# Optimization experiments

Measured on AMD Instinct MI355X. Metric: run time of the kernel, lower is better.

## Reference

```python
"""Hybrid bidirectional encoder trunk (DEPTH layers), applied to two request groups with shared weights.

Inputs:
  x_prompt (BATCH, SEQ, D_MODEL), x_sample (DEC_BATCH, DEC_SEQ, D_MODEL)
  c_prompt (BATCH, D_MODEL), c_sample (DEC_BATCH, D_MODEL)  per-sequence conditioning vectors
Outputs:
  (y_prompt (BATCH, SEQ, D_MODEL), y_sample (DEC_BATCH, DEC_SEQ, D_MODEL))

Every layer: half-step SwiGLU FFN -> token mixing -> half-step SwiGLU FFN (macaron),
each sub-layer wrapped in sandwich RMSNorm and adaLN shift/scale/gate from c.
Even layers mix with [A: chunked gMLP spatial gating | B: multi-scale centred pooling],
odd layers with [C: gated short convolution | D: 2-D Fourier mixing], each pair sharing
one combined input projection and one output projection.
"""
import functools
import jax, jax.numpy as jnp
from jax import lax
import numpy as np

D_MODEL = 1024
BATCH = 2
SEQ = 16384
DEPTH = 2
DEC_BATCH = 16
DEC_SEQ = 2048

D_FF = 2816
N_SUB = 3
N_MOD = 3
MIX_WIDTH = D_MODEL
CHUNK = 128
HEADS_A = 4
WIDTH_A = MIX_WIDTH // 2
DH_A = WIDTH_A // HEADS_A
GROUPS_B = 4
WIDTH_B = MIX_WIDTH - WIDTH_A
DH_B = WIDTH_B // GROUPS_B
POOL_WINDOWS = (2, 4, 8, 16)
WIDTH_C = MIX_WIDTH // 2
CONV_WIDTH = 3
GROUPS_D = 4
WIDTH_D = MIX_WIDTH - WIDTH_C
DH_D = WIDTH_D // GROUPS_D
IN_EVEN = 2 * WIDTH_A + WIDTH_B
IN_ODD = 3 * WIDTH_C + WIDTH_D
N_EVEN = (DEPTH + 1) // 2
N_ODD = DEPTH // 2
RMS_EPS = 1e-6
LN_EPS = 1e-5
ADA_SCALE = 0.25


def _rmsnorm(x, g):
    xf = x.astype(jnp.float32)
    y = xf * lax.rsqrt(jnp.mean(xf * xf, axis=-1, keepdims=True) + RMS_EPS)
    return (y * g.astype(jnp.float32)).astype(x.dtype)


def _layernorm(x, g, b):
    xf = x.astype(jnp.float32)
    mu = jnp.mean(xf, axis=-1, keepdims=True)
    var = jnp.mean(jnp.square(xf - mu), axis=-1, keepdims=True)
    y = (xf - mu) * lax.rsqrt(var + LN_EPS)
    return (y * g.astype(jnp.float32) + b.astype(jnp.float32)).astype(x.dtype)


def _swiglu(h, w_up, w_down):
    gate, up = jnp.split(h @ w_up, 2, axis=-1)
    return (jax.nn.silu(gate) * up) @ w_down


def _spatial_gating(u, v, ln_g, ln_b, w_s, b_s):
    b, s, _ = v.shape
    n = s // CHUNK
    vn = _layernorm(v, ln_g, ln_b).reshape(b, n, CHUNK, HEADS_A, DH_A)
    sv = jnp.einsum('hpq,bnqhd->bnphd', w_s, vn) + b_s.T[None, None, :, :, None]
    return u * sv.reshape(b, s, WIDTH_A)


def _multiscale_pool(z, w_pool, pool_scale):
    b, s, _ = z.shape
    zf = z.astype(jnp.float32)
    prefix = jnp.concatenate([jnp.zeros((b, 1, WIDTH_B), jnp.float32), jnp.cumsum(zf, axis=1)], axis=1)
    t = np.arange(s)
    outs = []
    for g, w in enumerate(POOL_WINDOWS):
        lo = np.clip(t - w // 2, 0, s)
        hi = np.clip(t + w // 2, 0, s)
        cnt = jnp.asarray((hi - lo).astype(np.float32))
        pg = prefix[..., g * DH_B:(g + 1) * DH_B]
        mean = (jnp.take(pg, jnp.asarray(hi), axis=1) - jnp.take(pg, jnp.asarray(lo), axis=1)) / cnt[None, :, None]
        outs.append(mean - zf[..., g * DH_B:(g + 1) * DH_B])
    d = jnp.stack(outs, axis=2).astype(z.dtype)
    y = jnp.einsum('bsgd,gde->bsge', d, w_pool) * pool_scale.reshape(GROUPS_B, DH_B)
    return y.reshape(b, s, WIDTH_B)


def _short_conv(c_gate, b_gate, xin, conv_w):
    z = c_gate * xin
    s = z.shape[1]
    pad = CONV_WIDTH // 2
    zp = jnp.pad(z, ((0, 0), (pad, CONV_WIDTH - 1 - pad), (0, 0)))
    conv = zp[:, 0:s] * conv_w[0]
    for k in range(1, CONV_WIDTH):
        conv = conv + zp[:, k:k + s] * conv_w[k]
    return b_gate * conv


def _fourier(z, fourier_g, fourier_w):
    b, s, _ = z.shape
    zg = _rmsnorm(z.reshape(b, s, GROUPS_D, DH_D), fourier_g)
    f = jnp.fft.fft2(zg.astype(jnp.float32), axes=(1, 3), norm='ortho').real.astype(z.dtype)
    y = jnp.einsum('bsgd,gde->bsge', f, fourier_w)
    return y.reshape(b, s, WIDTH_D)


def _mixer_even(h, w_in, ln_g, ln_b, w_s, b_s, w_pool, pool_scale, w_out):
    proj = h @ w_in
    u, v = jnp.split(jax.nn.gelu(proj[..., :2 * WIDTH_A], approximate=False), 2, axis=-1)
    ya = _spatial_gating(u, v, ln_g, ln_b, w_s, b_s)
    yb = _multiscale_pool(proj[..., 2 * WIDTH_A:], w_pool, pool_scale)
    return jnp.concatenate([ya, yb], axis=-1) @ w_out


def _mixer_odd(h, w_in, conv_w, fourier_g, fourier_w, w_out):
    proj = h @ w_in
    c_gate = proj[..., :WIDTH_C]
    b_gate = proj[..., WIDTH_C:2 * WIDTH_C]
    xin = proj[..., 2 * WIDTH_C:3 * WIDTH_C]
    yc = _short_conv(c_gate, b_gate, xin, conv_w)
    yd = _fourier(proj[..., 3 * WIDTH_C:], fourier_g, fourier_w)
    return jnp.concatenate([yc, yd], axis=-1) @ w_out


def _sublayer(x, mod_k, g_pre, g_post, fn, res_weight):
    shift, scale, gate = mod_k[:, 0, None], mod_k[:, 1, None], mod_k[:, 2, None]
    h = _rmsnorm(x, g_pre) * (1 + scale) + shift
    y = _rmsnorm(fn(h), g_post)
    return x + res_weight * (1 + gate) * y


def _trunk(x, c, ada_w, ada_b, norm_pre, norm_post, ffn1_w_up, ffn1_w_down, ffn2_w_up, ffn2_w_down,
           ev_w_in, ev_ln_g, ev_ln_b, ev_w_spatial, ev_b_spatial, ev_w_pool, ev_pool_scale, ev_w_out,
           od_w_in, od_conv_w, od_fourier_g, od_fourier_w, od_w_out):
    nb = c.shape[0]
    for l in range(DEPTH):
        mod = (jax.nn.silu(c) @ ada_w[l] + ada_b[l]).reshape(nb, N_SUB, N_MOD, D_MODEL)
        ffn1 = functools.partial(_swiglu, w_up=ffn1_w_up[l], w_down=ffn1_w_down[l])
        ffn2 = functools.partial(_swiglu, w_up=ffn2_w_up[l], w_down=ffn2_w_down[l])
        j = l // 2
        if l % 2 == 0:
            mixer = functools.partial(_mixer_even, w_in=ev_w_in[j], ln_g=ev_ln_g[j], ln_b=ev_ln_b[j],
                                      w_s=ev_w_spatial[j], b_s=ev_b_spatial[j], w_pool=ev_w_pool[j],
                                      pool_scale=ev_pool_scale[j], w_out=ev_w_out[j])
        else:
            mixer = functools.partial(_mixer_odd, w_in=od_w_in[j], conv_w=od_conv_w[j],
                                      fourier_g=od_fourier_g[j], fourier_w=od_fourier_w[j], w_out=od_w_out[j])
        x = _sublayer(x, mod[:, 0], norm_pre[l, 0], norm_post[l, 0], ffn1, 0.5)
        x = _sublayer(x, mod[:, 1], norm_pre[l, 1], norm_post[l, 1], mixer, 1.0)
        x = _sublayer(x, mod[:, 2], norm_pre[l, 2], norm_post[l, 2], ffn2, 0.5)
    return x


def setup_inputs(seed: int = 0) -> dict:
    key = jax.random.key(seed)
    ks = jax.random.split(key, 32)
    f32 = jnp.float32

    def nrm(k, shape, scale):
        return jax.random.normal(k, shape, f32) * scale

    d = D_MODEL
    return {
        'x_prompt': nrm(ks[0], (BATCH, SEQ, d), 1.0),
        'x_sample': nrm(ks[1], (DEC_BATCH, DEC_SEQ, d), 1.0),
        'c_prompt': nrm(ks[2], (BATCH, d), 1.0),
        'c_sample': nrm(ks[3], (DEC_BATCH, d), 1.0),
        'ada_w': nrm(ks[4], (DEPTH, d, N_SUB * N_MOD * d), ADA_SCALE * d ** -0.5),
        'ada_b': nrm(ks[5], (DEPTH, N_SUB * N_MOD * d), 0.02),
        'norm_pre': 1.0 + nrm(ks[6], (DEPTH, N_SUB, d), 0.1),
        'norm_post': 1.0 + nrm(ks[7], (DEPTH, N_SUB, d), 0.1),
        'ffn1_w_up': nrm(ks[8], (DEPTH, d, 2 * D_FF), d ** -0.5),
        'ffn1_w_down': nrm(ks[9], (DEPTH, D_FF, d), D_FF ** -0.5),
        'ffn2_w_up': nrm(ks[10], (DEPTH, d, 2 * D_FF), d ** -0.5),
        'ffn2_w_down': nrm(ks[11], (DEPTH, D_FF, d), D_FF ** -0.5),
        'ev_w_in': nrm(ks[12], (N_EVEN, d, IN_EVEN), d ** -0.5),
        'ev_ln_g': 1.0 + nrm(ks[13], (N_EVEN, WIDTH_A), 0.1),
        'ev_ln_b': nrm(ks[14], (N_EVEN, WIDTH_A), 0.02),
        'ev_w_spatial': nrm(ks[15], (N_EVEN, HEADS_A, CHUNK, CHUNK), CHUNK ** -0.5),
        'ev_b_spatial': 1.0 + nrm(ks[16], (N_EVEN, HEADS_A, CHUNK), 0.1),
        'ev_w_pool': nrm(ks[17], (N_EVEN, GROUPS_B, DH_B, DH_B), DH_B ** -0.5),
        'ev_pool_scale': 1.0 + nrm(ks[18], (N_EVEN, WIDTH_B), 0.1),
        'ev_w_out': nrm(ks[19], (N_EVEN, MIX_WIDTH, d), MIX_WIDTH ** -0.5),
        'od_w_in': nrm(ks[20], (N_ODD, d, IN_ODD), d ** -0.5),
        'od_conv_w': nrm(ks[21], (N_ODD, CONV_WIDTH, WIDTH_C), CONV_WIDTH ** -0.5),
        'od_fourier_g': 1.0 + nrm(ks[22], (N_ODD, GROUPS_D, DH_D), 0.1),
        'od_fourier_w': nrm(ks[23], (N_ODD, GROUPS_D, DH_D, DH_D), DH_D ** -0.5),
        'od_w_out': nrm(ks[24], (N_ODD, MIX_WIDTH, d), MIX_WIDTH ** -0.5),
    }


def reference(x_prompt, x_sample, c_prompt, c_sample, ada_w, ada_b, norm_pre, norm_post,
              ffn1_w_up, ffn1_w_down, ffn2_w_up, ffn2_w_down,
              ev_w_in, ev_ln_g, ev_ln_b, ev_w_spatial, ev_b_spatial, ev_w_pool, ev_pool_scale, ev_w_out,
              od_w_in, od_conv_w, od_fourier_g, od_fourier_w, od_w_out):
    y_prompt = _trunk(x_prompt, c_prompt, ada_w, ada_b, norm_pre, norm_post, ffn1_w_up, ffn1_w_down,
                      ffn2_w_up, ffn2_w_down, ev_w_in, ev_ln_g, ev_ln_b, ev_w_spatial, ev_b_spatial,
                      ev_w_pool, ev_pool_scale, ev_w_out, od_w_in, od_conv_w, od_fourier_g, od_fourier_w, od_w_out)
    y_sample = _trunk(x_sample, c_sample, ada_w, ada_b, norm_pre, norm_post, ffn1_w_up, ffn1_w_down,
                      ffn2_w_up, ffn2_w_down, ev_w_in, ev_ln_g, ev_ln_b, ev_w_spatial, ev_b_spatial,
                      ev_w_pool, ev_pool_scale, ev_w_out, od_w_in, od_conv_w, od_fourier_g, od_fourier_w, od_w_out)
    return (y_prompt, y_sample)
```

## Files before the change

### kernel.hip

```cpp
#include <hip/hip_runtime.h>
#include <hip/hip_cooperative_groups.h>
#include <cstdio>
namespace cg = cooperative_groups;
namespace pg8 {
#define PG8_LAS __attribute__((address_space(3)))
typedef unsigned short bf16_t;
typedef short bf16x8 __attribute__((ext_vector_type(8)));
typedef float f32x4 __attribute__((ext_vector_type(4)));
typedef unsigned u32x4 __attribute__((ext_vector_type(4)));
constexpr int BM = 256, BK = 64, HALF = 128, HTB = HALF * BK * 2  , STAGE_BYTES = 8 * HTB, NXCD = 8, WGM = 8;

__host__ __device__ __forceinline__ int lds_byte(int r, int c) { const int st = (r >> 4) * 2 + (c >> 5), rr = r & 15, cc = c & 31, ob = rr * 64 + cc * 2; return st * 1024 + (ob ^ (((ob >> 9) & 1) << 5)); }
__host__ __device__ __forceinline__ void stage_rc(int b, int& R, int& C) { const int st = b / 1024, sb = b % 1024, swz = sb ^ (((sb >> 9) & 1) << 5); R = (st >> 1) * 16 + swz / 64; C = (st & 1) * 32 + (swz % 64) / 2; }
__host__ __device__ __forceinline__ int perm32(int rho) { const int n = rho >> 4, i = rho & 15; return 8 * (i >> 2) + 4 * n + (i & 3); }

struct Unit { int pm, pn; };
struct Gemm { const bf16_t* A; const bf16_t* Bt; int M, N, K; };

struct StaticOrder {
    int nM, nN, nwg, G, c;
    __host__ __device__ void init(int M, int N, int G_, int c_) { nM = M / BM; nN = N / BM; nwg = nM * nN; G = G_; c = c_; }
    __host__ __device__ bool next(int i, Unit& u) const {
        const long L = (long)i * G + c; if (L >= nwg) return false;
        int wgid = (int)L; { const int q = nwg / NXCD, r = nwg % NXCD, xcd = wgid % NXCD, off = wgid / NXCD; wgid = (xcd < r ? xcd * (q + 1) : r * (q + 1) + (xcd - r) * q) + off; }
// ... 679 lines not shown
                a = a * rstd * g0 + b0; b = b * rstd * g1 + b1;
                u32x4 o; o.x = pk2(a[0], a[1]); o.y = pk2(a[2], a[3]); o.z = pk2(b[0], b[1]); o.w = pk2(b[2], b[3]);
                *(LAS u32x4*)(lds + q * PITCH + lane * 16) = o;
            }
        }
        __syncthreads();
        {
            const int h = wid >> 1, cw0 = wid * 64;
            for (int ph = 0; ph < 2; ++ph) {
                f32x4 acc[4][4];
#pragma unroll
                for (int a = 0; a < 4; ++a)
#pragma unroll
                    for (int b = 0; b < 4; ++b) acc[a][b] = (f32x4){0.f, 0.f, 0.f, 0.f};
#pragma unroll 1
                for (int kp = 0; kp < 2; ++kp) {
                    bf16x8 bw[2][4];
#pragma unroll
                    for (int k2 = 0; k2 < 2; ++k2)
#pragma unroll
                        for (int pt = 0; pt < 4; ++pt) bw[k2][pt] = *(const bf16x8*)(WSP + ((h * 128 + (ph * 4 + pt) * 16 + fr) * 128 + (kp * 2 + k2) * 32 + fq * 8));
#pragma unroll
                    for (int k2 = 0; k2 < 2; ++k2) {
                        const int ks = kp * 2 + k2;
                        bf16x8 af[4];
#pragma unroll
                        for (int ct = 0; ct < 4; ++ct) af[ct] = tr_frag(lds + (ks * 32 + fq * 8 + (fr >> 2)) * PITCH + (cw0 + ct * 16 + 4 * (fr & 3)) * 2, 4 * PITCH);
#pragma unroll
                        for (int ct = 0; ct < 4; ++ct)
#pragma unroll
                            for (int pt = 0; pt < 4; ++pt) acc[ct][pt] = mfma16(af[ct], bw[k2][pt], acc[ct][pt]);
                    }
                }
#pragma unroll
                for (int pt = 0; pt < 4; ++pt) {
                    const int pp = (ph * 4 + pt) * 16 + fr; const float bs = b_sp[h * 128 + pp];
#pragma unroll
                    for (int ct = 0; ct < 4; ++ct) {
                        const int c = cw0 + ct * 16 + fq * 4;
                        const u32x2 uw = *(const u32x2*)(PR + (tok0 + pp) * PRP + c);
                        u32x2 o; o.x = pk2(bf_lo(uw.x) * (acc[ct][pt][0] + bs), bf_hi(uw.x) * (acc[ct][pt][1] + bs)); o.y = pk2(bf_lo(uw.y) * (acc[ct][pt][2] + bs), bf_hi(uw.y) * (acc[ct][pt][3] + bs));
                        *(u32x2*)(YY + (tok0 + pp) * 1024 + c) = o;
                    }
                }
            }
        }
        {
            const int tl = wid * 16 + fr; const int pos = (int)(tok0 % (size_t)S) + tl;
            const int pos0 = (int)(tok0 % (size_t)S);
            PoolStage ps;
            pool_stage_load(ps, PR, WPT, tok0, pos0, S, 0, tid);
            __syncthreads();
            pool_stage_store(ps, lds, tid); pool_stage_load(ps, PR, WPT, tok0, pos0, S, 1, tid);
            __syncthreads();
            pool_compute<0>(lds, YY, pool_scale, tok0, tl, pos, S, fr, fq);
            __syncthreads();
            pool_stage_store(ps, lds, tid); pool_stage_load(ps, PR, WPT, tok0, pos0, S, 2, tid);
            __syncthreads();
            pool_compute<1>(lds, YY, pool_scale, tok0, tl, pos, S, fr, fq);
            __syncthreads();
            pool_stage_store(ps, lds, tid); pool_stage_load(ps, PR, WPT, tok0, pos0, S, 3, tid);
            __syncthreads();
            pool_compute<2>(lds, YY, pool_scale, tok0, tl, pos, S, fr, fq);
            __syncthreads();
            pool_stage_store(ps, lds, tid);
            __syncthreads();
            pool_compute<3>(lds, YY, pool_scale, tok0, tl, pos, S, fr, fq);
        }
        __syncthreads();
    }
}

DI void conv_part(const bf16_t* PR, bf16_t* YY, const float* conv_w, int S, int G, int wid, int lane) {
    const int gw = blockIdx.x * 8 + wid, NGW = G * 8;
    f32x4 w[3][2];
#pragma unroll
    for (int k = 0; k < 3; ++k) { w[k][0] = *(const f32x4*)(conv_w + k * 512 + lane * 8); w[k][1] = *(const f32x4*)(conv_w + k * 512 + lane * 8 + 4); }
#pragma unroll 4
    for (int r = gw; r < GROWS; r += NGW) {
        const int pos = r % S;
        const bf16_t* cz = PR + (size_t)r * PRP + lane * 8;
        const float m0 = (pos > 0) ? 1.0f : 0.0f, m2 = (pos < S - 1) ? 1.0f : 0.0f;
        const u32x4 c1 = *(const u32x4*)cz, c0 = *(const u32x4*)(cz - (pos > 0 ? PRP : 0)), c2 = *(const u32x4*)(cz + (pos < S - 1 ? PRP : 0)), bg = *(const u32x4*)(cz + 512);
        const f32x4 w00 = w[0][0] * m0, w01 = w[0][1] * m0, w20 = w[2][0] * m2, w21 = w[2][1] * m2;
        f32x4 a0 = (f32x4){bf_lo(c0.x), bf_hi(c0.x), bf_lo(c0.y), bf_hi(c0.y)} * w00 + (f32x4){bf_lo(c1.x), bf_hi(c1.x), bf_lo(c1.y), bf_hi(c1.y)} * w[1][0] + (f32x4){bf_lo(c2.x), bf_hi(c2.x), bf_lo(c2.y), bf_hi(c2.y)} * w20;
        f32x4 a1 = (f32x4){bf_lo(c0.z), bf_hi(c0.z), bf_lo(c0.w), bf_hi(c0.w)} * w01 + (f32x4){bf_lo(c1.z), bf_hi(c1.z), bf_lo(c1.w), bf_hi(c1.w)} * w[1][1] + (f32x4){bf_lo(c2.z), bf_hi(c2.z), bf_lo(c2.w), bf_hi(c2.w)} * w21;
        a0 = a0 * (f32x4){bf_lo(bg.x), bf_hi(bg.x), bf_lo(bg.y), bf_hi(bg.y)}; a1 = a1 * (f32x4){bf_lo(bg.z), bf_hi(bg.z), bf_lo(bg.w), bf_hi(bg.w)};
        u32x4 o; o.x = pk2(a0[0], a0[1]); o.y = pk2(a0[2], a0[3]); o.z = pk2(a1[0], a1[1]); o.w = pk2(a1[2], a1[3]);
        *(u32x4*)(YY + (size_t)r * 1024 + lane * 8) = o;
    }
}

template <int R, int QB>
DI void four_stage1(const bf16_t* PR, bf16_t* UB, const bf16_t* WF, const bf16_t* FCp, const bf16_t* FSp, const f32x2* TW, int nb, int G, int wid, int lane) {
    constexpr int NT = R / 16, KS = (R + 31) / 32, KW = KS * 32, S = R * 128, NQB = 128 / QB;
    const int fr = lane & 15, fq = lane >> 4, e0 = wid * 16;
    const int nunits = nb * 4 * NQB;
    for (int un = blockIdx.x; un < nunits; un += G) {
        const int q0 = (un % NQB) * QB, g = (un / NQB) & 3, b = un / (4 * NQB);
        bf16x8 wP[4], wQ[4];
#pragma unroll
        for (int ks = 0; ks < 4; ++ks) { wP[ks] = *(const bf16x8*)(WF + ((g * 256 + e0 + fr) * 128 + ks * 32 + fq * 8)); wQ[ks] = *(const bf16x8*)(WF + ((g * 256 + 128 + e0 + fr) * 128 + ks * 32 + fq * 8)); }
        unsigned pP[QB][NT][2], pQ[QB][NT][2];
#pragma unroll
        for (int rt = 0; rt < NT; ++rt) {
#pragma unroll
            for (int qi = 0; qi < QB; ++qi) {
                const size_t tok = (size_t)b * S + 128 * (rt * 16 + fr) + q0 + qi;
                const bf16_t* zp = PR + tok * PRP + 1024 + g * 128 + fq * 8;
                bf16x8 a[4]; float ss = 0.f;
#pragma unroll
                for (int ks = 0; ks < 4; ++ks) a[ks] = *(const bf16x8*)(zp + ks * 32);
#pragma unroll
                for (int ks = 0; ks < 4; ++ks)
#pragma unroll
                    for (int k = 0; k < 8; ++k) { const float f = __uint_as_float(((unsigned)(unsigned short)a[ks][k]) << 16); ss += f * f; }
                ss += __shfl_xor(ss, 16); ss += __shfl_xor(ss, 32);
                const float rs = rsqrtf(ss * (1.0f / 128.0f) + 1e-6f);
                f32x4 dP = (f32x4){0.f, 0.f, 0.f, 0.f}, dQ = dP;
#pragma unroll
                for (int ks = 0; ks < 4; ++ks) { dP = mfma16(a[ks], wP[ks], dP); dQ = mfma16(a[ks], wQ[ks], dQ); }
#pragma unroll
                for (int j = 0; j < 4; ++j) { const float sj = __shfl(rs, fq * 4 + j); dP[j] *= sj; dQ[j] *= sj; }
                pP[qi][rt][0] = pk2(dP[0], dP[1]); pP[qi][rt][1] = pk2(dP[2], dP[3]); pQ[qi][rt][0] = pk2(dQ[0], dQ[1]); pQ[qi][rt][1] = pk2(dQ[2], dQ[3]);
            }
            if ((rt & 3) == 3) asm volatile("" ::: "memory");
        }
#pragma unroll 2
        for (int k1t = 0; k1t < NT; ++k1t) {
            bf16x8 aC[KS], aS[KS];
#pragma unroll
            for (int s = 0; s < KS; ++s) { aC[s] = *(const bf16x8*)(FCp + ((k1t * 16 + fr) * KW + s * 32 + fq * 8)); aS[s] = *(const bf16x8*)(FSp + ((k1t * 16 + fr) * KW + s * 32 + fq * 8)); }
#pragma unroll
            for (int qi = 0; qi < QB; ++qi) {
                f32x4 Ur = (f32x4){0.f, 0.f, 0.f, 0.f}, V = Ur;
#pragma unroll
                for (int s = 0; s < KS; ++s) {
                    u32x4 bp, bq;
                    bp.x = pP[qi][2 * s][0]; bp.y = pP[qi][2 * s][1]; bq.x = pQ[qi][2 * s][0]; bq.y = pQ[qi][2 * s][1];
                    if (2 * s + 1 < NT) { bp.z = pP[qi][(2 * s + 1) % NT][0]; bp.w = pP[qi][(2 * s + 1) % NT][1]; bq.z = pQ[qi][(2 * s + 1) % NT][0]; bq.w = pQ[qi][(2 * s + 1) % NT][1]; }
                    else { bp.z = 0u; bp.w = 0u; bq.z = 0u; bq.w = 0u; }
                    const u32x4 bnq = bq ^ 0x80008000u;
                    const bf16x8 BP = __builtin_bit_cast(bf16x8, bp), BQ = __builtin_bit_cast(bf16x8, bq), BNQ = __builtin_bit_cast(bf16x8, bnq);
                    Ur = mfma16(aC[s], BP, Ur); Ur = mfma16(aS[s], BNQ, Ur); V = mfma16(aS[s], BP, V); V = mfma16(aC[s], BQ, V);
                }
                const int q = q0 + qi;
#pragma unroll
                for (int j = 0; j < 4; ++j) {
                    const int k1 = k1t * 16 + fq * 4 + j; const f32x2 tw = TW[q * R + k1];
                    const float upr = Ur[j] * tw.x - V[j] * tw.y, upi = -(V[j] * tw.x + Ur[j] * tw.y);
                    bf16_t* o = UB + ((((size_t)b * R + k1) * 2) * 128 + q) * 512 + g * 128 + e0 + fr;
                    o[0] = (bf16_t)f2bf(upr); o[(size_t)128 * 512] = (bf16_t)f2bf(upi);
                }
            }
        }
    }
}

DI void four_stage1_p(LAS unsigned char* lds, const bf16_t* PR, bf16_t* UB, const bf16_t* WF, const bf16_t* FCp, const bf16_t* FSp, const f32x2* TW, int nb, int G, int tid, int wid, int lane) {
    constexpr int R = 128, S = R * 128, PT = 272, TC_OFF = 0, TS_OFF = 128 * PT, Z_OFF = 256 * PT, TW_OFF = 384 * PT;
    const int fr = lane & 15, fq = lane >> 4, e0 = wid * 16;
    const int nunits = nb * 4 * 128;
    {
#pragma unroll
        for (int i = 0; i < 4; ++i) { const int idx = tid + NTHR * i; const u32x4 c = *(const u32x4*)(FCp + (idx >> 4) * 128 + (idx & 15) * 8), sn = *(const u32x4*)(FSp + (idx >> 4) * 128 + (idx & 15) * 8);
            *(LAS u32x4*)(lds + TC_OFF + (idx >> 4) * PT + (idx & 15) * 16) = c; *(LAS u32x4*)(lds + TS_OFF + (idx >> 4) * PT + (idx & 15) * 16) = sn; }
    }
    u32x4 zr[4]; u32x4 twr = (u32x4){0u, 0u, 0u, 0u};
    int un = blockIdx.x;
    if (un < nunits) { const int q = un & 127, g = (un >> 7) & 3, b = un >> 9;
#pragma unroll
        for (int i = 0; i < 4; ++i) { const int idx = tid + NTHR * i; zr[i] = *(const u32x4*)(PR + ((size_t)b * S + 128 * (idx >> 4) + q) * PRP + 1024 + g * 128 + (idx & 15) * 8); }
        if (tid < 64) twr = *(const u32x4*)((const float*)(TW + q * R) + tid * 4); }
    for (; un < nunits; un += G) {
        const int q = un & 127, g = (un >> 7) & 3, b = un >> 9;
        bf16x8 wP[4], wQ[4];
#pragma unroll
        for (int ks = 0; ks < 4; ++ks) { wP[ks] = *(const bf16x8*)(WF + ((g * 256 + e0 + fr) * 128 + ks * 32 + fq * 8)); wQ[ks] = *(const bf16x8*)(WF + ((g * 256 + 128 + e0 + fr) * 128 + ks * 32 + fq * 8)); }
        __syncthreads();
#pragma unroll
        for (int i = 0; i < 4; ++i) { const int idx = tid + NTHR * i; *(LAS u32x4*)(lds + Z_OFF + (idx >> 4) * PT + (idx & 15) * 16) = zr[i]; }
        if (tid < 64) *(LAS u32x4*)(lds + TW_OFF + tid * 16) = twr;
        { const int un2 = un + G;
          if (un2 < nunits) { const int q2 = un2 & 127, g2 = (un2 >> 7) & 3, b2 = un2 >> 9;
#pragma unroll
            for (int i = 0; i < 4; ++i) { const int idx = tid + NTHR * i; zr[i] = *(const u32x4*)(PR + ((size_t)b2 * S + 128 * (idx >> 4) + q2) * PRP + 1024 + g2 * 128 + (idx & 15) * 8); }
            if (tid < 64) twr = *(const u32x4*)((const float*)(TW + q2 * R) + tid * 4); } }
        __syncthreads();
        unsigned pP[8][2], pQ[8][2];
#pragma unroll
        for (int rt = 0; rt < 8; ++rt) {
            bf16x8 a[4]; float ss = 0.f;
#pragma unroll
            for (int ks = 0; ks < 4; ++ks) a[ks] = *(const LAS bf16x8*)(lds + Z_OFF + (rt * 16 + fr) * PT + (ks * 32 + fq * 8) * 2);
#pragma unroll
            for (int ks = 0; ks < 4; ++ks)
#pragma unroll
                for (int k = 0; k < 8; ++k) { const float f = __uint_as_float(((unsigned)(unsigned short)a[ks][k]) << 16); ss += f * f; }
            ss += __shfl_xor(ss, 16); ss += __shfl_xor(ss, 32);
            const float rs = rsqrtf(ss * (1.0f / 128.0f) + 1e-6f);
            f32x4 dP = (f32x4){0.f, 0.f, 0.f, 0.f}, dQ = dP;
#pragma unroll
            for (int ks = 0; ks < 4; ++ks) { dP = mfma16(a[ks], wP[ks], dP); dQ = mfma16(a[ks], wQ[ks], dQ); }
#pragma unroll
            for (int j = 0; j < 4; ++j) { const float sj = __shfl(rs, fq * 4 + j); dP[j] *= sj; dQ[j] *= sj; }
            pP[rt][0] = pk2(dP[0], dP[1]); pP[rt][1] = pk2(dP[2], dP[3]); pQ[rt][0] = pk2(dQ[0], dQ[1]); pQ[rt][1] = pk2(dQ[2], dQ[3]);
            if ((rt & 3) == 3) asm volatile("" ::: "memory");
        }
#pragma unroll 2
        for (int k1t = 0; k1t < 8; ++k1t) {
            bf16x8 aC[4], aS[4];
#pragma unroll
            for (int sx = 0; sx < 4; ++sx) { aC[sx] = *(const LAS bf16x8*)(lds + TC_OFF + (k1t * 16 + fr) * PT + (sx * 32 + fq * 8) * 2); aS[sx] = *(const LAS bf16x8*)(lds + TS_OFF + (k1t * 16 + fr) * PT + (sx * 32 + fq * 8) * 2); }
            const f32x4 twa = *(const LAS f32x4*)(lds + TW_OFF + (k1t * 16 + fq * 4) * 8), twb = *(const LAS f32x4*)(lds + TW_OFF + (k1t * 16 + fq * 4) * 8 + 16);
            f32x4 Ur = (f32x4){0.f, 0.f, 0.f, 0.f}, V = Ur;
#pragma unroll
            for (int sx = 0; sx < 4; ++sx) {
                u32x4 bp, bq;
                bp.x = pP[2 * sx][0]; bp.y = pP[2 * sx][1]; bq.x = pQ[2 * sx][0]; bq.y = pQ[2 * sx][1];
                bp.z = pP[2 * sx + 1][0]; bp.w = pP[2 * sx + 1][1]; bq.z = pQ[2 * sx + 1][0]; bq.w = pQ[2 * sx + 1][1];
                const u32x4 bnq = bq ^ 0x80008000u;
                const bf16x8 BP = __builtin_bit_cast(bf16x8, bp), BQ = __builtin_bit_cast(bf16x8, bq), BNQ = __builtin_bit_cast(bf16x8, bnq);
                Ur = mfma16(aC[sx], BP, Ur); Ur = mfma16(aS[sx], BNQ, Ur); V = mfma16(aS[sx], BP, V); V = mfma16(aC[sx], BQ, V);
            }
            const float tcs[4] = {twa[0], twa[2], twb[0], twb[2]}, tsn[4] = {twa[1], twa[3], twb[1], twb[3]};
#pragma unroll
            for (int j = 0; j < 4; ++j) {
                const int k1 = k1t * 16 + fq * 4 + j;
                const float upr = Ur[j] * tcs[j] - V[j] * tsn[j], upi = -(V[j] * tcs[j] + Ur[j] * tsn[j]);
                bf16_t* o = UB + ((((size_t)b * R + k1) * 2) * 128 + q) * 512 + g * 128 + e0 + fr;
                o[0] = (bf16_t)f2bf(upr); o[(size_t)128 * 512] = (bf16_t)f2bf(upi);
            }
        }
    }
    __syncthreads();
}

DI void four_stage1_s(LAS unsigned char* lds, const bf16_t* PR, bf16_t* UB, const bf16_t* WF, const bf16_t* FCp, const bf16_t* FSp, const f32x2* TW, int nb, int G, int tid, int wid, int lane) {
    constexpr int R = 16, S = R * 128, QB = 4, NQB = 32, PT = 272;
    const int fr = lane & 15, fq = lane >> 4, e0 = wid * 16;
    const int nunits = nb * 4 * NQB;
    const bool uniform = (G % 128) == 0;
    int un = blockIdx.x;
    if (un >= nunits) return;
    int q0 = (un % NQB) * QB, g = (un / NQB) & 3;
    bf16x8 wP[4], wQ[4], aC, aS; f32x4 twv[QB][2];
    u32x4 zr[2];
#define S1S_CONST() do { _Pragma("unroll") for (int ks = 0; ks < 4; ++ks) { wP[ks] = *(const bf16x8*)(WF + ((g * 256 + e0 + fr) * 128 + ks * 32 + fq * 8)); wQ[ks] = *(const bf16x8*)(WF + ((g * 256 + 128 + e0 + fr) * 128 + ks * 32 + fq * 8)); } \
        _Pragma("unroll") for (int qi = 0; qi < QB; ++qi) { const f32x4* tp = (const f32x4*)(TW + (q0 + qi) * R + fq * 4); twv[qi][0] = tp[0]; twv[qi][1] = tp[1]; } } while (0)
    aC = *(const bf16x8*)(FCp + (fr * 32 + fq * 8)); aS = *(const bf16x8*)(FSp + (fr * 32 + fq * 8));
    S1S_CONST();
    { const int b = un / (4 * NQB);
#pragma unroll
      for (int i = 0; i < 2; ++i) { const int idx = tid + NTHR * i, row = idx >> 4; zr[i] = *(const u32x4*)(PR + ((size_t)b * S + 128 * (row & 15) + q0 + (row >> 4)) * PRP + 1024 + g * 128 + (idx & 15) * 8); } }
    for (; un < nunits; un += G) {
        const int b = un / (4 * NQB);
        __syncthreads();
#pragma unroll
        for (int i = 0; i < 2; ++i) { const int idx = tid + NTHR * i; *(LAS u32x4*)(lds + (idx >> 4) * PT + (idx & 15) * 16) = zr[i]; }
        const int un2 = un + G; int q0n = q0, gn = g;
        if (un2 < nunits) { const int b2 = un2 / (4 * NQB); q0n = (un2 % NQB) * QB; gn = (un2 / NQB) & 3;
#pragma unroll
            for (int i = 0; i < 2; ++i) { const int idx = tid + NTHR * i, row = idx >> 4; zr[i] = *(const u32x4*)(PR + ((size_t)b2 * S + 128 * (row & 15) + q0n + (row >> 4)) * PRP + 1024 + gn * 128 + (idx & 15) * 8); } }
        __syncthreads();
#pragma unroll
        for (int qi = 0; qi < QB; ++qi) {
            bf16x8 a[4]; float ss = 0.f;
#pragma unroll
            for (int ks = 0; ks < 4; ++ks) a[ks] = *(const LAS bf16x8*)(lds + (qi * 16 + fr) * PT + (ks * 32 + fq * 8) * 2);
#pragma unroll
            for (int ks = 0; ks < 4; ++ks)
#pragma unroll
                for (int k = 0; k < 8; ++k) { const float f = __uint_as_float(((unsigned)(unsigned short)a[ks][k]) << 16); ss += f * f; }
            ss += __shfl_xor(ss, 16); ss += __shfl_xor(ss, 32);
            const float rs = rsqrtf(ss * (1.0f / 128.0f) + 1e-6f);
            f32x4 dP = (f32x4){0.f, 0.f, 0.f, 0.f}, dQ = dP;
#pragma unroll
            for (int ks = 0; ks < 4; ++ks) { dP = mfma16(a[ks], wP[ks], dP); dQ = mfma16(a[ks], wQ[ks], dQ); }
#pragma unroll
            for (int j = 0; j < 4; ++j) { const float sj = __shfl(rs, fq * 4 + j); dP[j] *= sj; dQ[j] *= sj; }
            u32x4 bp, bq; bp.x = pk2(dP[0], dP[1]); bp.y = pk2(dP[2], dP[3]); bp.z = 0u; bp.w = 0u; bq.x = pk2(dQ[0], dQ[1]); bq.y = pk2(dQ[2], dQ[3]); bq.z = 0u; bq.w = 0u;
            const u32x4 bnq = bq ^ 0x80008000u;
            const bf16x8 BP = __builtin_bit_cast(bf16x8, bp), BQ = __builtin_bit_cast(bf16x8, bq), BNQ = __builtin_bit_cast(bf16x8, bnq);
            f32x4 Ur = (f32x4){0.f, 0.f, 0.f, 0.f}, V = Ur;
            Ur = mfma16(aC, BP, Ur); Ur = mfma16(aS, BNQ, Ur); V = mfma16(aS, BP, V); V = mfma16(aC, BQ, V);
            const int q = q0 + qi;
            const float tcs[4] = {twv[qi][0][0], twv[qi][0][2], twv[qi][1][0], twv[qi][1][2]}, tsn[4] = {twv[qi][0][1], twv[qi][0][3], twv[qi][1][1], twv[qi][1][3]};
#pragma unroll
            for (int j = 0; j < 4; ++j) {
                const int k1 = fq * 4 + j;
                const float upr = Ur[j] * tcs[j] - V[j] * tsn[j], upi = -(V[j] * tcs[j] + Ur[j] * tsn[j]);
                bf16_t* o = UB + ((((size_t)b * R + k1) * 2) * 128 + q) * 512 + g * 128 + e0 + fr;
                o[0] = (bf16_t)f2bf(upr); o[(size_t)128 * 512] = (bf16_t)f2bf(upi);
            }
        }
        if (!uniform && un2 < nunits) { q0 = q0n; g = gn; S1S_CONST(); }
    }
#undef S1S_CONST
    __syncthreads();
}

template <int R>
DI void four_stage2(LAS unsigned char* lds, const bf16_t* UB, bf16_t* YY, const bf16_t* FC2, const bf16_t* FS2, int nb, int G, int tid, int wid, int lane) {
    constexpr int PITCH2 = 544, S = R * 128;
    const float norm = rsqrtf((float)S * 128.0f);
    const int fr = lane & 15, fq = lane >> 4, c0 = wid * 32;
    const int nunits = nb * R * 2;
    for (int un = blockIdx.x; un < nunits; un += G) {
        const int ch2 = un & 1, k1 = (un >> 1) % R, b = (un >> 1) / R;
        const bf16_t* src = UB + (((size_t)b * R + k1) * 2) * 128 * 512 + ch2 * 256;
#pragma unroll
        for (int pass = 0; pass < 16; ++pass) { const int row = pass * 16 + (tid >> 5), seg = tid & 31;
            const u32x4 w = *(const u32x4*)(src + (size_t)row * 512 + seg * 8); *(LAS u32x4*)(lds + row * PITCH2 + seg * 16) = w; }
        __syncthreads();
        f32x4 acc[2][8];
#pragma unroll
        for (int a = 0; a < 2; ++a)
#pragma unroll
            for (int k = 0; k < 8; ++k) acc[a][k] = (f32x4){0.f, 0.f, 0.f, 0.f};
        bf16x8 fa[8];
#pragma unroll
        for (int k2t = 0; k2t < 8; ++k2t) fa[k2t] = *(const bf16x8*)(FC2 + ((k2t * 16 + fr) * 128 + fq * 8));
#pragma unroll 2
        for (int it = 0; it < 8; ++it) {
            const int comp = it >> 2, ks = it & 3, itn = (it + 1) & 7;
            bf16x8 fn[8];
            { const bf16_t* Fn = (itn >> 2) ? FS2 : FC2;
#pragma unroll
              for (int k2t = 0; k2t < 8; ++k2t) fn[k2t] = *(const bf16x8*)(Fn + ((k2t * 16 + fr) * 128 + (itn & 3) * 32 + fq * 8)); }
            bf16x8 uf[2];
#pragma unroll
            for (int ct = 0; ct < 2; ++ct) uf[ct] = tr_frag(lds + (comp * 128 + ks * 32 + fq * 8 + (fr >> 2)) * PITCH2 + (c0 + ct * 16 + 4 * (fr & 3)) * 2, 4 * PITCH2);
#pragma unroll
            for (int k2t = 0; k2t < 8; ++k2t)
#pragma unroll
                for (int ct = 0; ct < 2; ++ct) acc[ct][k2t] = mfma16(uf[ct], fa[k2t], acc[ct][k2t]);
#pragma unroll
            for (int k2t = 0; k2t < 8; ++k2t) fa[k2t] = fn[k2t];
        }
#pragma unroll
        for (int k2t = 0; k2t < 8; ++k2t) {
            const size_t tok = (size_t)b * S + (size_t)R * (k2t * 16 + fr) + k1;
#pragma unroll
            for (int ct = 0; ct < 2; ++ct) { const f32x4 y = acc[ct][k2t] * norm; u32x2 o; o.x = pk2(y[0], y[1]); o.y = pk2(y[2], y[3]);
                *(u32x2*)(YY + tok * 1024 + 512 + ch2 * 256 + c0 + ct * 16 + fq * 4) = o; }
        }
        __syncthreads();
    }
}

__global__ void __launch_bounds__(NTHR, 2) mega_fwd(Params p) {
    extern __shared__ __attribute__((aligned(16))) unsigned char lds_raw[];
    LAS unsigned char* lds = (LAS unsigned char*)lds_raw;
    cg::grid_group grid = cg::this_grid();
    const int tid = threadIdx.x, lane = tid & 63, wid = __builtin_amdgcn_readfirstlane(tid >> 6), G = gridDim.x;
    unsigned char* ws = p.ws;
    int pc = 0;
#define PH_BEGIN if (pc >= p.ph_lo && pc < p.ph_hi) {
    volatile LAS unsigned* bst = (volatile LAS unsigned*)(lds + LDS_BYTES - 64);
    if (tid < 2) bst[tid] = 0u;
    __syncthreads();
    if (p.ph_lo > p.ph_hi) grid.sync();
    XcdBarrier xbar = xcd_barrier_post((unsigned*)(ws + WS_BAR), bst);
    if (tid == 0) { (void)__hip_atomic_fetch_max(&xbar.bar[XB_CLS(blockIdx.x & 7u)], xbar.x + 1u, __ATOMIC_RELAXED, __HIP_MEMORY_SCOPE_AGENT); (void)__hip_atomic_fetch_max(&xbar.bar[XB_CLS(8u + (blockIdx.x & 7u))], 16u - xbar.x, __ATOMIC_RELAXED, __HIP_MEMORY_SCOPE_AGENT); }
    bool local_ok = false, seam_local = false, seam_noacq = false, seam_skip = false;
#define PH_END } ++pc; if (pc == 1) { xcd_barrier(xbar); \
        local_ok = (G == 256) && (bst[0] == 32u) && (bst[1] == 8u) && (xb_ld(&xbar.bar[XB_TMO]) == 0u); \
        for (unsigned cc = 0; cc < 8u; ++cc) local_ok = local_ok && (xb_ld(&xbar.bar[XB_CLS(cc)]) + xb_ld(&xbar.bar[XB_CLS(8u + cc)]) == 17u); } \
    else if (seam_skip && local_ok) { } else if (seam_local && local_ok) { team_barrier(xbar, !seam_noacq); } else { xcd_barrier(xbar); }

    PH_BEGIN
#if PHMASK & 1
#if PROBE & 16
 for (int rep = 0; rep < 2; ++rep)
#endif
 setup_phase(p, lds, G, tid, wid, lane);
#endif
 PH_END

    bf16_t* H = (bf16_t*)(ws + WS_H); bf16_t* T = (bf16_t*)(ws + WS_T); bf16_t* BIG = (bf16_t*)(ws + WS_BIG); bf16_t* UB = (bf16_t*)(ws + WS_T);     _Float16* XH = (_Float16*)(ws + WS_XH);
    const float* mod = (const float*)(ws + WS_MOD);
    for (int gi = 0; gi < 2; ++gi) {
        const int S = gi ? 2048 : 16384, nb = gi ? 16 : 2;
        const float* xsrc = p.in[gi];
        float* xo = p.out + (size_t)gi * GROWS * D;
        for (int ls = 0; ls < 7; ++ls) {
            const int l = ls / 3, sub = ls % 3;
            const bool odd = (l & 1), last = (ls == 6), first = (ls == 0);
            const int nsteps = last ? 1 : (sub != 1 ? 3 : (odd ? 5 : 4));
            for (int step = 0; step < nsteps; ++step) {
                int kind = 1;
                if (step == 0) kind = 0;
                else if (sub == 1 && step == 2) kind = odd ? 3 : 2;
                else if (sub == 1 && odd && step == 3) kind = 4;
                seam_noacq = (kind == 1 && sub != 1 && step == 2);
                seam_skip = (kind == 0 && last);
                seam_local = !((kind == 1 && sub == 1) || kind == 3 || kind == 4);
                PH_BEGIN
                int tid = threadIdx.x; asm volatile("" : "+v"(tid));
                const int lane = tid & 63, wid = __builtin_amdgcn_readfirstlane(tid >> 6);
                if (kind == 0) {
#if PHMASK & 2
#ifndef STAG2
#define STAG2 0
#endif
                    if (STAG2 && local_ok && ((gi == 0 && ls == 0) || sub == 2) && ((blockIdx.x >> 3) & 1)) { for (int zz = 0; zz < STAG2; ++zz) __builtin_amdgcn_s_sleep(127); }
                    const int lp = sub > 0 ? l : l - 1, sp = sub > 0 ? sub - 1 : 2, lpp = first ? 0 : lp, lc = last ? 0 : l;
#if PROBE & 4
                    norm_phase(ls <= 1 ? xsrc : nullptr, XH, last ? (float*)BIG : nullptr, (_Float16*)BIG, T, H, !first, !last,
                               mod + (size_t)lpp * 18 * 9216 + (sp * 3 + 2) * 1024, p.in[7] + (lpp * 3 + sp) * 1024, sp == 1 ? 1.0f : 0.5f,
                               mod + (size_t)lc * 18 * 9216 + (sub * 3) * 1024, p.in[6] + (lc * 3 + sub) * 1024, gi, G, wid, lane);
#endif
                    norm_phase(ls <= 1 ? xsrc : nullptr, XH, last ? xo : nullptr, XH, T, H, !first, !last,
                               mod + (size_t)lpp * 18 * 9216 + (sp * 3 + 2) * 1024, p.in[7] + (lpp * 3 + sp) * 1024, sp == 1 ? 1.0f : 0.5f,
                               mod + (size_t)lc * 18 * 9216 + (sub * 3) * 1024, p.in[6] + (lc * 3 + sub) * 1024, gi, G, wid, lane);
#endif
                } else if (kind == 1) {
                    const bf16_t* A; const bf16_t* Bt; bf16_t* O; int N, K, ldc, mode;
                    if (sub != 1) {
                        const int wi = l * 2 + (sub >> 1);
                        if (step == 1) { A = H; Bt = (const bf16_t*)(ws + WS_WUP) + (size_t)wi * 5632 * 1024; O = BIG; N = 5632; K = 1024; ldc = DFF; mode = 3; }
                        else { A = BIG; Bt = (const bf16_t*)(ws + WS_WDN) + (size_t)wi * 1024 * 2816; O = T; N = 1024; K = DFF; ldc = D; mode = 0; }
                    } else if (step == 1) { A = H; Bt = (const bf16_t*)(ws + (odd ? WS_ODIN : WS_EVIN)); O = BIG; N = odd ? 2048 : 1536; K = 1024; ldc = PRP; mode = odd ? 2 : 1; }
                    else { A = H; Bt = (const bf16_t*)(ws + (odd ? WS_ODOUT : WS_EVOUT)); O = T; N = 1024; K = 1024; ldc = D; mode = 0; }
#if PROBE & 2
                    for (int rep = 0; rep < 2; ++rep)
#endif
                    run_gemm(lds, A, Bt, GROWS, N, K, O, ldc, mode, G);
                } else if (kind == 2) {
#if PHMASK & 8
#if PROBE & (8 | 32)
                    for (int rep = 0; rep < 2; ++rep)
#endif
                    even_core(lds, BIG, H, (const bf16_t*)(ws + WS_WSP), (const bf16_t*)(ws + WS_WPT), p.in[13], p.in[14], p.in[16], p.in[18], S, G, tid, wid, lane);
#endif
                } else if (kind == 3) {
#if PHMASK & 16
#if PROBE & (8 | 64)
                    for (int rep = 0; rep < 2; ++rep) {
#else
                    {
#endif
                    conv_part(BIG, H, p.in[21], S, G, wid, lane);
                    if (gi == 0) four_stage1_p(lds, BIG, UB, (const bf16_t*)(ws + WS_WF), (const bf16_t*)(ws + WS_FC1), (const bf16_t*)(ws + WS_FS1), (const f32x2*)(ws + WS_TW128), nb, G, tid, wid, lane);
                    else four_stage1_s(lds, BIG, UB, (const bf16_t*)(ws + WS_WF), (const bf16_t*)(ws + WS_FC16), (const bf16_t*)(ws + WS_FS16), (const f32x2*)(ws + WS_TW16), nb, G, tid, wid, lane);
                    }
#endif
                } else {
#if PHMASK & 32
#if PROBE & (8 | 128)
                    for (int rep = 0; rep < 2; ++rep) {
#else
                    {
#endif
                    if (gi == 0) four_stage2<128>(lds, UB, H, (const bf16_t*)(ws + WS_FC2), (const bf16_t*)(ws + WS_FS2), nb, G, tid, wid, lane);
                    else four_stage2<16>(lds, UB, H, (const bf16_t*)(ws + WS_FC2), (const bf16_t*)(ws + WS_FS2), nb, G, tid, wid, lane);
                    }
#endif
                }
                PH_END
            }
        }
    }
}

extern "C" void kernel_launch(void* const* d_in, const int* in_sizes, int n_in, void* d_out, int out_size, void* d_ws, size_t ws_size, hipStream_t stream) {
    static int grid = 0;
    if (grid == 0) {
        if (n_in != 25 || ws_size < WS_END || out_size != 2 * GROWS * D) { fprintf(stderr, "kernel_launch: unexpected shapes (n_in %d, out %d, ws %zu)\n", n_in, out_size, ws_size); grid = -1; return; }
        int dev = 0, cus = 0, per_cu = 0;
        hipGetDevice(&dev); hipDeviceGetAttribute(&cus, hipDeviceAttributeMultiprocessorCount, dev);
        hipFuncSetAttribute((const void*)mega_fwd, hipFuncAttributeMaxDynamicSharedMemorySize, LDS_BYTES);
        if (hipOccupancyMaxActiveBlocksPerMultiprocessor(&per_cu, (const void*)mega_fwd, NTHR, LDS_BYTES) != hipSuccess || per_cu < 1) per_cu = 1;
        (void)hipGetLastError();
        grid = cus * 1;
    }
    if (grid < 0) return;
    Params p{};
    for (int i = 0; i < 25; ++i) p.in[i] = (const float*)d_in[i];
    p.out = (float*)d_out; p.ws = (unsigned char*)d_ws; p.ph_lo = 0; p.ph_hi = 1 << 20;
    (void)hipMemsetAsync((unsigned char*)d_ws + WS_BAR, 0, XB_WORDS_ALL * sizeof(unsigned), stream);
    void* args[] = {&p};
    hipError_t e = hipLaunchCooperativeKernel((const void*)mega_fwd, dim3(grid), dim3(NTHR), args, LDS_BYTES, stream);
    if (e != hipSuccess) fprintf(stderr, "cooperative launch failed: %s (grid %d)\n", hipGetErrorString(e), grid);
}
```

Baseline: 5.707 ms.

## Stage Fourier twiddles in LDS, split units finer, prefetch next U tile into registers

The second Fourier stage now keeps the cosine and sine twiddle matrices in LDS once per block instead of re-reading them from global memory every iteration. Work units are split into four 128-column quarters instead of two halves, so there are more units to spread across blocks and each wave does one column tile. The next unit's U tile is prefetched into registers while the current one computes, overlapping global loads with MFMA work. In exchange each unit now has two barriers, there are more LDS fragment reads, and register pressure rises from the held prefetch tile.

Measured after the change: 5.669 ms. Within noise of the previous version (-0.7%).

```diff
diff --git a/kernel.hip b/kernel.hip
--- a/kernel.hip
+++ b/kernel.hip
@@ -1005,51 +1005,44 @@
 
 template <int R>
 DI void four_stage2(LAS unsigned char* lds, const bf16_t* UB, bf16_t* YY, const bf16_t* FC2, const bf16_t* FS2, int nb, int G, int tid, int wid, int lane) {
-    constexpr int PITCH2 = 544, S = R * 128;
+    constexpr int PT = 272, S = R * 128, FC_OFF = 0, FS_OFF = 128 * PT, U_OFF = 256 * PT;
     const float norm = rsqrtf((float)S * 128.0f);
-    const int fr = lane & 15, fq = lane >> 4, c0 = wid * 32;
-    const int nunits = nb * R * 2;
+    const int fr = lane & 15, fq = lane >> 4, c0 = wid * 16;
+    const int nunits = nb * R * 4;
+#pragma unroll
+    for (int i = 0; i < 4; ++i) { const int idx = tid + NTHR * i; const u32x4 c = *(const u32x4*)(FC2 + (idx >> 4) * 128 + (idx & 15) * 8), sn = *(const u32x4*)(FS2 + (idx >> 4) * 128 + (idx & 15) * 8);
+        *(LAS u32x4*)(lds + FC_OFF + (idx >> 4) * PT + (idx & 15) * 16) = c; *(LAS u32x4*)(lds + FS_OFF + (idx >> 4) * PT + (idx & 15) * 16) = sn; }
+    u32x4 tile[8];
+    if ((int)blockIdx.x < nunits) { const int u0 = blockIdx.x; const bf16_t* src = UB + (((size_t)((u0 >> 2) / R) * R + ((u0 >> 2) % R)) * 2) * 128 * 512 + (u0 & 3) * 128;
+#pragma unroll
+        for (int i = 0; i < 8; ++i) { const int idx = tid + NTHR * i; tile[i] = *(const u32x4*)(src + (size_t)(idx >> 4) * 512 + (idx & 15) * 8); } }
     for (int un = blockIdx.x; un < nunits; un += G) {
-        const int ch2 = un & 1, k1 = (un >> 1) % R, b = (un >> 1) / R;
-        const bf16_t* src = UB + (((size_t)b * R + k1) * 2) * 128 * 512 + ch2 * 256;
-#pragma unroll
-        for (int pass = 0; pass < 16; ++pass) { const int row = pass * 16 + (tid >> 5), seg = tid & 31;
-            const u32x4 w = *(const u32x4*)(src + (size_t)row * 512 + seg * 8); *(LAS u32x4*)(lds + row * PITCH2 + seg * 16) = w; }
+        const int cq = un & 3, k1 = (un >> 2) % R, b = (un >> 2) / R;
         __syncthreads();
-        f32x4 acc[2][8];
-#pragma unroll
-        for (int a = 0; a < 2; ++a)
-#pragma unroll
-            for (int k = 0; k < 8; ++k) acc[a][k] = (f32x4){0.f, 0.f, 0.f, 0.f};
-        bf16x8 fa[8];
-#pragma unroll
-        for (int k2t = 0; k2t < 8; ++k2t) fa[k2t] = *(const bf16x8*)(FC2 + ((k2t * 16 + fr) * 128 + fq * 8));
-#pragma unroll 2
+#pragma unroll
+        for (int i = 0; i < 8; ++i) { const int idx = tid + NTHR * i; *(LAS u32x4*)(lds + U_OFF + (idx >> 4) * PT + (idx & 15) * 16) = tile[i]; }
+        if (un + G < nunits) { const int u2 = un + G; const bf16_t* src = UB + (((size_t)((u2 >> 2) / R) * R + ((u2 >> 2) % R)) * 2) * 128 * 512 + (u2 & 3) * 128;
+#pragma unroll
+            for (int i = 0; i < 8; ++i) { const int idx = tid + NTHR * i; tile[i] = *(const u32x4*)(src + (size_t)(idx >> 4) * 512 + (idx & 15) * 8); } }
+        __syncthreads();
+        f32x4 acc[8];
+#pragma unroll
+        for (int k = 0; k < 8; ++k) acc[k] = (f32x4){0.f, 0.f, 0.f, 0.f};
+#pragma unroll
         for (int it = 0; it < 8; ++it) {
-            const int comp = it >> 2, ks = it & 3, itn = (it + 1) & 7;
-            bf16x8 fn[8];
-            { const bf16_t* Fn = (itn >> 2) ? FS2 : FC2;
-#pragma unroll
-              for (int k2t = 0; k2t < 8; ++k2t) fn[k2t] = *(const bf16x8*)(Fn + ((k2t * 16 + fr) * 128 + (itn & 3) * 32 + fq * 8)); }
-            bf16x8 uf[2];
-#pragma unroll
-            for (int ct = 0; ct < 2; ++ct) uf[ct] = tr_frag(lds + (comp * 128 + ks * 32 + fq * 8 + (fr >> 2)) * PITCH2 + (c0 + ct * 16 + 4 * (fr & 3)) * 2, 4 * PITCH2);
-#pragma unroll
-            for (int k2t = 0; k2t < 8; ++k2t)
-#pragma unroll
-                for (int ct = 0; ct < 2; ++ct) acc[ct][k2t] = mfma16(uf[ct], fa[k2t], acc[ct][k2t]);
-#pragma unroll
-            for (int k2t = 0; k2t < 8; ++k2t) fa[k2t] = fn[k2t];
+            const int comp = it >> 2, ks = it & 3;
+            const bf16x8 uf = tr_frag(lds + U_OFF + (comp * 128 + ks * 32 + fq * 8 + (fr >> 2)) * PT + (c0 + 4 * (fr & 3)) * 2, 4 * PT);
+#pragma unroll
+            for (int k2t = 0; k2t < 8; ++k2t) { const bf16x8 fa = *(const LAS bf16x8*)(lds + (comp ? FS_OFF : FC_OFF) + (k2t * 16 + fr) * PT + (ks * 32 + fq * 8) * 2); acc[k2t] = mfma16(uf, fa, acc[k2t]); }
         }
 #pragma unroll
         for (int k2t = 0; k2t < 8; ++k2t) {
             const size_t tok = (size_t)b * S + (size_t)R * (k2t * 16 + fr) + k1;
-#pragma unroll
-            for (int ct = 0; ct < 2; ++ct) { const f32x4 y = acc[ct][k2t] * norm; u32x2 o; o.x = pk2(y[0], y[1]); o.y = pk2(y[2], y[3]);
-                *(u32x2*)(YY + tok * 1024 + 512 + ch2 * 256 + c0 + ct * 16 + fq * 4) = o; }
-        }
-        __syncthreads();
-    }
+            const f32x4 y = acc[k2t] * norm; u32x2 o; o.x = pk2(y[0], y[1]); o.y = pk2(y[2], y[3]);
+            *(u32x2*)(YY + tok * 1024 + 512 + cq * 128 + c0 + fq * 4) = o;
+        }
+    }
+    __syncthreads();
 }
 
 __global__ void __launch_bounds__(NTHR, 2) mega_fwd(Params p) {
```
